# Kernel tuning notes

Hardware: AMD Instinct MI355X
Metric: run time of the kernel (lower is better)

Reference implementation:

```python
"""Hybrid streaming-encoder block: parallel head groups (Hymba-style) mixing a Mamba-2 SSD group
and a stick-breaking attention group, sandwich RMSNorm, dense SwiGLU channel mixer.

Inputs:  x (BATCH, SEQ, D_MODEL) float32 plus per-layer parameters stacked on a leading DEPTH axis.
Output:  (BATCH, SEQ, D_MODEL).
"""
import math
import jax, jax.numpy as jnp
from jax import lax
import numpy as np

D_MODEL = 1024
BATCH = 8
SEQ = 2048
DEPTH = 1

CHUNK = 64
Q_BLOCK = 128

SSD_HEADS = 8
SSD_HEAD_DIM = 64
D_SSD = SSD_HEADS * SSD_HEAD_DIM
SSD_GROUPS = 2
SSD_STATE = 128
CONV_WIDTH = 4
D_CONV = D_SSD + 2 * SSD_GROUPS * SSD_STATE

SB_HEADS = 8
SB_HEAD_DIM = 64
D_SB = SB_HEADS * SB_HEAD_DIM

D_MIX = D_SSD + D_SB
D_IN_PROJ = D_SSD + D_CONV + SSD_HEADS + 3 * D_SB

D_FF = int(math.ceil(8 * D_MODEL / 3 / 256) * 256)
EPS = 1e-6


def rms_norm(x, g):
    xf = x.astype(jnp.float32)
    y = xf * lax.rsqrt(jnp.mean(xf * xf, axis=-1, keepdims=True) + EPS)
    return (y * g.astype(jnp.float32)).astype(x.dtype)


def causal_depthwise_conv(u, w, b):
    k = w.shape[0]
    out = lax.conv_general_dilated(
        u, w[:, None, :].astype(u.dtype), window_strides=(1,), padding=[(k - 1, 0)],
        dimension_numbers=("NWC", "WIO", "NWC"), feature_group_count=u.shape[-1])
    return out + b.astype(u.dtype)


def segsum(a):
    t = a.shape[-1]
    cs = jnp.cumsum(a, axis=-1)
    diff = cs[..., :, None] - cs[..., None, :]
    mask = jnp.tril(jnp.ones((t, t), dtype=bool))
    return jnp.where(mask, diff, -jnp.inf)


def ssd_scan(xs, dt, a, bm, cm):
    b_, seq, n_heads, p = xs.shape
    g, n = bm.shape[-2:]
    r = n_heads // g
    c = seq // CHUNK
    x = (xs * dt[..., None]).reshape(b_, c, CHUNK, g, r, p)
    adt = (dt * a).reshape(b_, c, CHUNK, g, r).transpose(0, 3, 4, 1, 2)
    bc = bm.reshape(b_, c, CHUNK, g, n)
    cc = cm.reshape(b_, c, CHUNK, g, n)
    a_cs = jnp.cumsum(adt, axis=-1)
    decay_in = jnp.exp(segsum(adt))
    cb = jnp.einsum("bclgn,bcsgn->bgcls", cc, bc)
    y_diag = jnp.einsum("bgcls,bgrcls,bcsgrp->bclgrp", cb, decay_in, x)
    decay_states = jnp.exp(a_cs[..., -1:] - a_cs)
    chunk_states = jnp.einsum("bclgn,bgrcl,bclgrp->bcgrpn", bc, decay_states, x)
    chunk_decay = jnp.exp(a_cs[..., -1])

    def step(state, inp):
        s_c, d_c = inp
        return state * d_c[..., None, None] + s_c, state

    init = jnp.zeros_like(chunk_states[:, 0])
    _, prev = lax.scan(step, init, (jnp.moveaxis(chunk_states, 1, 0), jnp.moveaxis(chunk_decay, -1, 0)))
    prev = jnp.moveaxis(prev, 0, 1)
    y_off = jnp.einsum("bclgn,bcgrpn,bgrcl->bclgrp", cc, prev, jnp.exp(a_cs))
    return (y_diag + y_off).reshape(b_, seq, n_heads, p)


def stick_breaking_attention(q, k, v):
    seq, d = q.shape[2], q.shape[3]
    scale = 1.0 / math.sqrt(d)
    outs = []
    for i in range(seq // Q_BLOCK):
        start = i * Q_BLOCK
        end = start + Q_BLOCK
        kb = k[:, :, :end]
        vb = v[:, :, :end]
        z = jnp.einsum("bhqd,bhkd->bhqk", q[:, :, start:end], kb).astype(jnp.float32) * scale
        t_idx = start + jnp.arange(Q_BLOCK)
        s_idx = jnp.arange(end)
        strict = s_idx[None, :] < t_idx[:, None]
        log_1mb = jnp.where(strict, jax.nn.log_sigmoid(-z), 0.0)
        after = lax.cumsum(log_1mb, axis=3, reverse=True) - log_1mb
        w = jnp.where(strict, jnp.exp(jax.nn.log_sigmoid(z) + after), 0.0)
        outs.append(jnp.einsum("bhqk,bhkd->bhqd", w.astype(vb.dtype), vb))
    return jnp.concatenate(outs, axis=2)


def setup_inputs(seed: int = 0) -> dict:
    key = jax.random.key(seed)
    ks = jax.random.split(key, 20)
    f32 = jnp.float32

    def gain(k, n):
        return 1.0 + 0.02 * jax.random.normal(k, (DEPTH, n), f32)

    x = jax.random.normal(ks[0], (BATCH, SEQ, D_MODEL), f32)
    w_in = jax.random.normal(ks[1], (DEPTH, D_MODEL, D_IN_PROJ), f32) * D_MODEL ** -0.5
    conv_w = jax.random.normal(ks[2], (DEPTH, CONV_WIDTH, D_CONV), f32) * CONV_WIDTH ** -0.5
    conv_b = 0.02 * jax.random.normal(ks[3], (DEPTH, D_CONV), f32)
    dt0 = jnp.exp(jax.random.uniform(ks[4], (DEPTH, SSD_HEADS), f32, math.log(1e-3), math.log(1e-1)))
    dt_bias = dt0 + jnp.log(-jnp.expm1(-dt0))
    a_log = jnp.log(jax.random.uniform(ks[5], (DEPTH, SSD_HEADS), f32, 1.0, 16.0))
    d_skip = 1.0 + 0.1 * jax.random.normal(ks[6], (DEPTH, SSD_HEADS), f32)
    w_out = jax.random.normal(ks[7], (DEPTH, D_MIX, D_MODEL), f32) * D_MIX ** -0.5
    w_gate = jax.random.normal(ks[8], (DEPTH, D_MODEL, D_FF), f32) * D_MODEL ** -0.5
    w_up = jax.random.normal(ks[9], (DEPTH, D_MODEL, D_FF), f32) * D_MODEL ** -0.5
    w_down = jax.random.normal(ks[10], (DEPTH, D_FF, D_MODEL), f32) * D_FF ** -0.5
    return {
        "x": x,
        "pre_mix_gain": gain(ks[11], D_MODEL),
        "w_in": w_in,
        "conv_w": conv_w,
        "conv_b": conv_b,
        "dt_bias": dt_bias,
        "a_log": a_log,
        "d_skip": d_skip,
        "ssd_norm_gain": gain(ks[12], D_SSD),
        "sb_norm_gain": gain(ks[13], D_SB),
        "w_out": w_out,
        "post_mix_gain": gain(ks[14], D_MODEL),
        "pre_ffn_gain": gain(ks[15], D_MODEL),
        "w_gate": w_gate,
        "w_up": w_up,
        "w_down": w_down,
        "post_ffn_gain": gain(ks[16], D_MODEL),
    }


def reference(x, pre_mix_gain, w_in, conv_w, conv_b, dt_bias, a_log, d_skip, ssd_norm_gain,
              sb_norm_gain, w_out, post_mix_gain, pre_ffn_gain, w_gate, w_up, w_down, post_ffn_gain):
    b_, seq, _ = x.shape
    splits = np.cumsum([D_SSD, D_CONV, SSD_HEADS, D_SB, D_SB]).tolist()
    for layer in range(DEPTH):
        h = rms_norm(x, pre_mix_gain[layer])
        proj = h @ w_in[layer]
        z, xbc, dt_raw, q, k, v = jnp.split(proj, splits, axis=-1)

        xbc = jax.nn.silu(causal_depthwise_conv(xbc, conv_w[layer], conv_b[layer]))
        xs, bm, cm = jnp.split(xbc, [D_SSD, D_SSD + SSD_GROUPS * SSD_STATE], axis=-1)
        xs = xs.astype(jnp.float32).reshape(b_, seq, SSD_HEADS, SSD_HEAD_DIM)
        bm = bm.astype(jnp.float32).reshape(b_, seq, SSD_GROUPS, SSD_STATE)
        cm = cm.astype(jnp.float32).reshape(b_, seq, SSD_GROUPS, SSD_STATE)
        dt = jax.nn.softplus(dt_raw.astype(jnp.float32) + dt_bias[layer].astype(jnp.float32))
        a = -jnp.exp(a_log[layer].astype(jnp.float32))
        y = ssd_scan(xs, dt, a, bm, cm) + d_skip[layer].astype(jnp.float32)[:, None] * xs
        y = y.reshape(b_, seq, D_SSD) * jax.nn.silu(z.astype(jnp.float32))
        y = rms_norm(y.reshape(b_, seq, SSD_GROUPS, D_SSD // SSD_GROUPS),
                     ssd_norm_gain[layer].reshape(SSD_GROUPS, D_SSD // SSD_GROUPS))
        y_ssd = y.reshape(b_, seq, D_SSD).astype(x.dtype)

        def heads(t):
            return t.reshape(b_, seq, SB_HEADS, SB_HEAD_DIM).transpose(0, 2, 1, 3)
        o = stick_breaking_attention(heads(q), heads(k), heads(v)).transpose(0, 2, 1, 3)
        o = rms_norm(o, sb_norm_gain[layer].reshape(SB_HEADS, SB_HEAD_DIM))
        y_sb = o.reshape(b_, seq, D_SB).astype(x.dtype)

        mix = jnp.concatenate([y_ssd, y_sb], axis=-1) @ w_out[layer]
        x = x + rms_norm(mix, post_mix_gain[layer])

        h = rms_norm(x, pre_ffn_gain[layer])
        f = (jax.nn.silu(h @ w_gate[layer]) * (h @ w_up[layer])) @ w_down[layer]
        x = x + rms_norm(f, post_ffn_gain[layer])
    return x
```

## Files before the change

### kernel.hip

```cpp
#define REPMASK 0
#include <hip/hip_runtime.h>
#include <hip/hip_cooperative_groups.h>
#include <cstdio>
#include <cstdint>
namespace cg = cooperative_groups;
#ifndef REPMASK
#define REPMASK 0
#endif

constexpr int NB = 8, SEQ = 2048, DM = 1024, M = NB * SEQ;
constexpr int DIN = 3080;
constexpr int N1 = 3072;
constexpr int PZ = 0, PX = 512, PQ = 1536, PK = 2048, PV = 2560;
constexpr int DFF = 2816, N3 = 2 * DFF;
constexpr int NH = 8, HD = 64, NST = 128, CH = 64, NCH = SEQ / CH;
constexpr float EPS = 1e-6f;
constexpr float LOG2E = 1.4426950408889634f;
constexpr float QSCALE = 0.125f * LOG2E;

constexpr size_t MiB = 1u << 20;
constexpr size_t WS_W1 = 0, WS_W2 = 6 * MiB, WS_W3 = 8 * MiB, WS_W4 = 19 * MiB;
constexpr size_t WS_DT = 25 * MiB;
constexpr size_t WS_CD = 25 * MiB + 512 * 1024;
constexpr size_t WS_H = 26 * MiB;
constexpr size_t WS_PROJ = 58 * MiB;
constexpr size_t WS_CS = 154 * MiB;
constexpr size_t WS_XC = 186 * MiB;
constexpr size_t WS_CTL = 218 * MiB;
constexpr size_t WS_PB = 219 * MiB;
constexpr size_t WS_END = 251 * MiB;

constexpr int LDS_BYTES = 147456;
constexpr int NTHR = 512, NWAVES = 8;

#define LAS __attribute__((address_space(3)))
typedef unsigned short bf16;
typedef unsigned v4u __attribute__((ext_vector_type(4)));
typedef unsigned v2u __attribute__((ext_vector_type(2)));
typedef float v4f __attribute__((ext_vector_type(4)));
typedef float f32x16 __attribute__((ext_vector_type(16)));

__device__ __forceinline__ unsigned f2bf(float f) { unsigned u = __builtin_bit_cast(unsigned, f); return (u + 0x7fffu + ((u >> 16) & 1u)) >> 16; }
typedef float f32x2_t __attribute__((ext_vector_type(2)));
typedef __bf16 bf16x2_t __attribute__((ext_vector_type(2)));
__device__ __forceinline__ unsigned cvtpk(float lo, float hi) { f32x2_t v = {lo, hi}; bf16x2_t b = __builtin_convertvector(v, bf16x2_t); return __builtin_bit_cast(unsigned, b); }
__device__ __forceinline__ unsigned pk2(float lo, float hi) { return cvtpk(lo, hi); }
__device__ __forceinline__ void wt8(void* p, unsigned lo, unsigned hi) { __hip_atomic_store((unsigned long long*)p, (unsigned long long)lo | ((unsigned long long)hi << 32), __ATOMIC_RELAXED, __HIP_MEMORY_SCOPE_AGENT); }
__device__ __forceinline__ __amdgpu_buffer_rsrc_t wt_rsrc(void* base, unsigned bytes) { return __builtin_amdgcn_make_buffer_rsrc(base, 0, (int)bytes, 0x00020000); }
__device__ __forceinline__ void wt16(__amdgpu_buffer_rsrc_t r, unsigned byte_off, v4u v) { __builtin_amdgcn_raw_buffer_store_b128(v, r, (int)byte_off, 0, 16); }
__device__ __forceinline__ float bf2f(unsigned b) { return __builtin_bit_cast(float, b << 16); }
__device__ __forceinline__ float bflo(unsigned w) { return __builtin_bit_cast(float, w << 16); }
__device__ __forceinline__ float bfhi(unsigned w) { return __builtin_bit_cast(float, w & 0xffff0000u); }
__device__ __forceinline__ float wave_sum(float v) {
#pragma unroll
    for (int o = 1; o < 64; o <<= 1) v += __shfl_xor(v, o);
    return v;
}
__device__ __forceinline__ float siluf(float v) { return v / (1.f + __expf(-v)); }
__device__ __forceinline__ float silu_fast(float v) { return v * __builtin_amdgcn_rcpf(1.f + __builtin_amdgcn_exp2f(-LOG2E * v)); }
__device__ __forceinline__ float softplusf(float v) { return fmaxf(v, 0.f) + log1pf(__expf(-fabsf(v))); }

namespace pg8 {
#define PG8_LAS __attribute__((address_space(3)))
typedef unsigned short bf16_t;
typedef short bf16x8 __attribute__((ext_vector_type(8)));
typedef float f32x4 __attribute__((ext_vector_type(4)));
typedef unsigned u32x4 __attribute__((ext_vector_type(4)));
constexpr int BM = 256, BK = 64, HALF = 128, HTB = HALF * BK * 2  , STAGE_BYTES = 8 * HTB, NXCD = 8, WGM = 8;

__host__ __device__ __forceinline__ int lds_byte(int r, int c) { const int st = (r >> 4) * 2 + (c >> 5), rr = r & 15, cc = c & 31, ob = rr * 64 + cc * 2; return st * 1024 + (ob ^ (((ob >> 9) & 1) << 5)); }
__host__ __device__ __forceinline__ void stage_rc(int b, int& R, int& C) { const int st = b / 1024, sb = b % 1024, swz = sb ^ (((sb >> 9) & 1) << 5); R = (st >> 1) * 16 + swz / 64; C = (st & 1) * 32 + (swz % 64) / 2; }
__host__ __device__ __forceinline__ int perm32(int rho) { const int n = rho >> 4, i = rho & 15; return 8 * (i >> 2) + 4 * n + (i & 3); }

struct Unit { int pm, pn; };
struct Gemm { const bf16_t* A; const bf16_t* Bt; int M, N, K; };

struct StaticOrder {
    int nM, nN, nwg, G, c;
    __host__ __device__ void init(int M, int N, int G_, int c_) { nM = M / BM; nN = N / BM; nwg = nM * nN; G = G_; c = c_; }
    __host__ __device__ bool next(int i, Unit& u) const {
        const long L = (long)i * G + c; if (L >= nwg) return false;
        int wgid = (int)L; { const int q = nwg / NXCD, r = nwg % NXCD, xcd = wgid % NXCD, off = wgid / NXCD; wgid = (xcd < r ? xcd * (q + 1) : r * (q + 1) + (xcd - r) * q) + off; }
        const int nig = WGM * nN, gid = wgid / nig, fm = gid * WGM, gsz = (nM - fm) < WGM ? (nM - fm) : WGM;
        u.pm = fm + ((wgid % nig) % gsz); u.pn = (wgid % nig) / gsz; return true;
    }
    __device__ __forceinline__ void a_ready(const Unit&) const {}
    __device__ __forceinline__ void done(const Unit&) const {}
};

__device__ __forceinline__ unsigned cvt_pk_bf16(float lo, float hi) { unsigned r; asm volatile("v_cvt_pk_bf16_f32 %0, %1, %2" : "=v"(r) : "v"(lo), "v"(hi)); return r; }
template <class Epi, class Sched, bool ALIGN_EPI = false, bool SP2 = false>
__device__ __forceinline__ void gemm_phase(PG8_LAS unsigned char* lds, const Gemm g, const Sched& S, const Epi& E) {
    const int tid = threadIdx.x, wid = __builtin_amdgcn_readfirstlane(tid >> 6), lane = tid & 63, wr = wid >> 2, wc = wid & 3, fr = lane & 15, fq = lane >> 4;
    const int K = g.K, nt = K / BK;
    unsigned voffA[2], voffB[2];
#pragma unroll
    for (int i = 0; i < 2; ++i) { int R, C; stage_rc(tid * 16 + i * 8192, R, C); const int Rb = Epi::PERM ? ((R & ~31) + perm32(R & 31)) : R;
        voffA[i] = (unsigned)(R * K + C) * 2u; voffB[i] = (unsigned)(Rb * K + C) * 2u; }
    const size_t kstep = (size_t)(BK * 2);
    const size_t hstep = (size_t)HALF * K * 2;
    const size_t tstep = 2 * hstep;
    const unsigned ldsw = (unsigned)wid * 1024u;
    const int aoff = lds_byte(wr * 64 + fr, fq * 8), boff = lds_byte(wc * 32 + fr, fq * 8);
#define PG8_SA(b, h) (((b) * 2 + (h)) * HTB)
#define PG8_SB(b, h) ((4 + (b) * 2 + (h)) * HTB)
#define PG8_STAGE(bufoff, gbase, voff) do { _Pragma("unroll") for (int _i = 0; _i < 2; ++_i) \
        __builtin_amdgcn_global_load_lds((const unsigned*)((const char*)(gbase) + (voff)[_i]), (PG8_LAS unsigned*)(lds + (bufoff) + ldsw + _i * 8192), 16, 0, 0); } while (0)
#define PG8_LDA(dst, b, h) do { _Pragma("unroll") for (int m = 0; m < 4; ++m) _Pragma("unroll") for (int k = 0; k < 2; ++k) dst[m][k] = *(const PG8_LAS bf16x8*)(lds + PG8_SA(b, h) + aoff + m * 2048 + k * 1024); } while (0)
#define PG8_LDB(dst, b, h) do { _Pragma("unroll") for (int n = 0; n < 2; ++n) _Pragma("unroll") for (int k = 0; k < 2; ++k) dst[n][k] = *(const PG8_LAS bf16x8*)(lds + PG8_SB(b, h) + boff + n * 2048 + k * 1024); } while (0)
#define PG8_MMA(ai, bj, At, Bt) do { __builtin_amdgcn_s_setprio(1); _Pragma("unroll") for (int m = 0; m < 4; ++m) _Pragma("unroll") for (int n = 0; n < 2; ++n) _Pragma("unroll") for (int k = 0; k < 2; ++k) \
// ... 587 lines not shown
        int cur = 0, it = 0;
        for (int pj = npair - 1; pj >= 0; --pj, ++it) {
            if (pj > 0) { const size_t t = (size_t)(pj - 1) * 128 * N1;
                kr0 = *(const v4u*)(kg + t); vr0 = *(const v4u*)(kg + t + (PV - PK)); kr1 = *(const v4u*)(kg2 + t); vr1 = *(const v4u*)(kg2 + t + (PV - PK)); }
            LAS unsigned char* bh = lds + cur * (2 * AT_BUF); LAS unsigned char* bl = bh + AT_BUF;
            if (!wdone) {
                attn_tile<false>(bh, bh + AT_KBYTES, qf, o0, o1, carry, qrel, l32, hh, vbase0, vbase1);
                if (__builtin_amdgcn_ballot_w64(carry >= 3.5527137e-15f) != 0ull)
                    attn_tile<false>(bl, bl + AT_KBYTES, qf, o0, o1, carry, qrel, l32, hh, vbase0, vbase1);
                wdone = __builtin_amdgcn_ballot_w64(carry >= 3.5527137e-15f) == 0ull;
            }
            if (lane == 0) dflag[(it & 1) * 8 + w] = wdone ? 1u : 0u;
            if (pj > 0) { LAS unsigned char* nb = lds + (cur ^ 1) * (2 * AT_BUF);
                *(LAS v4u*)(nb + AT_BUF + kwoff) = kr0; *(LAS v4u*)(nb + AT_BUF + vwoff) = vr0; *(LAS v4u*)(nb + kwoff) = kr1; *(LAS v4u*)(nb + vwoff) = vr1; }
            __syncthreads();
            cur ^= 1;
            const v4u f0 = *(const LAS v4u*)(dflag + (it & 1) * 8), f1 = *(const LAS v4u*)(dflag + (it & 1) * 8 + 4);
            if (__builtin_amdgcn_readfirstlane((f0.x & f0.y & f0.z & f0.w) & (f1.x & f1.y & f1.z & f1.w)) != 0u) break;
        }
    }
    float ss = 0.f;
#pragma unroll
    for (int i = 0; i < 16; ++i) ss += o0[i] * o0[i] + o1[i] * o1[i];
    ss += __shfl_xor(ss, 32);
    const float rstd = rsqrtf(ss * (1.f / 64.f) + EPS);
    bf16* yp = YC + (rowbase + q0 + l32) * 1024 + 512 + h * 64 + 4 * hh;
    const float* gp = a.sb_norm_gain + h * 64 + 4 * hh;
#pragma unroll
    for (int g = 0; g < 4; ++g) {
        const v4f g0 = *(const v4f*)(gp + 8 * g), g1 = *(const v4f*)(gp + 32 + 8 * g);
        v2u s0, s1;
        s0.x = pk2(o0[4 * g] * rstd * g0.x, o0[4 * g + 1] * rstd * g0.y); s0.y = pk2(o0[4 * g + 2] * rstd * g0.z, o0[4 * g + 3] * rstd * g0.w);
        s1.x = pk2(o1[4 * g] * rstd * g1.x, o1[4 * g + 1] * rstd * g1.y); s1.y = pk2(o1[4 * g + 2] * rstd * g1.z, o1[4 * g + 3] * rstd * g1.w);
        *(v2u*)(yp + 8 * g) = s0; *(v2u*)(yp + 32 + 8 * g) = s1;
    }
}

__device__ __forceinline__ void phase_attn(const Args& a, LAS unsigned char* lds) {
    for (int pid = blockIdx.x; pid < 256; pid += gridDim.x) {
        int bh, qp;
        if (gridDim.x == 256) { const int xcd = pid & 7, j = pid >> 3; bh = xcd * 8 + (j >> 2); qp = j & 3; }
        else { bh = pid >> 2; qp = pid & 3; }
        attn_unit(a, lds, bh >> 3, bh & 7, 7 - qp);
        attn_unit(a, lds, bh >> 3, bh & 7, qp);
    }
}

constexpr int SD_DT = 0, SD_ACS = 1024, SD_WB = 2048, SD_X = 4096, SD_XS = 576, SD_B = 40960, SD_BS = 320, SD_C = 61440, SD_Z = 81920, SD_ZS = 528;

__device__ __forceinline__ float ssd_dt_load(const Args& a, int b, int c, int g) {
    const int tid = threadIdx.x;
    if (tid >= 256) return 0.f;
    return ((const float*)(a.ws + WS_DT))[((size_t)b * SEQ + 64 * c + (tid & 63)) * 8 + 4 * g + (tid >> 6)];
}
template <bool S1>
__device__ __forceinline__ void ssd_dt(const Args& a, LAS unsigned char* lds, int b, int c, int g, float dtraw) {
    const int tid = threadIdx.x, lane = tid & 63;
    if (tid < 256) {
        const int hl = tid >> 6, h = 4 * g + hl;
        const float dtv = softplusf(dtraw + a.dt_bias[h]);
        float cs = dtv * (-__expf(a.a_log[h]));
#pragma unroll
        for (int o = 1; o < 64; o <<= 1) { const float t = __shfl_up(cs, o); if (lane >= o) cs += t; }
        ((LAS float*)(lds + SD_DT))[hl * 64 + lane] = dtv;
        ((LAS float*)(lds + SD_ACS))[hl * 64 + lane] = cs;
        if (S1) {
            const float tot = __shfl(cs, 63);
            ((LAS float*)(lds + SD_WB))[hl * 64 + lane] = __expf(tot - cs) * dtv;
            if (lane == 63) ((float*)(a.ws + WS_CD))[((size_t)b * NCH + c) * 8 + h] = __expf(tot);
        }
    }
}

struct ConvIn { unsigned halo[3]; unsigned vin[32]; };
__device__ __forceinline__ void ssd_conv_load(const Args& a, ConvIn& r, int b, int c, int th, int col) {
    const bf16* PROJ = (const bf16*)(a.ws + WS_PROJ);
    const int t0 = 64 * c + 32 * th;
    const bf16* src = PROJ + ((size_t)b * SEQ + t0) * N1 + PX + col;
#pragma unroll
    for (int j = 0; j < 3; ++j) { unsigned v = 0u; if (t0 - 3 + j >= 0) v = *(const unsigned*)(src + (ptrdiff_t)(j - 3) * N1); r.halo[j] = v; }
#pragma unroll
    for (int i = 0; i < 32; ++i) r.vin[i] = *(const unsigned*)(src + (size_t)i * N1);
}
template <bool SCALE, bool LDSOUT = true, bool GOUT = false>
__device__ __forceinline__ void ssd_conv_compute(const Args& a, const ConvIn& r, LAS unsigned char* dst, int dstride, int th, int col, const LAS float* wsc, bf16* gdst = nullptr) {
    float w0[4], w1[4];
#pragma unroll
    for (int j = 0; j < 4; ++j) { w0[j] = a.conv_w[j * 1024 + col]; w1[j] = a.conv_w[j * 1024 + col + 1]; }
    const float b0 = a.conv_b[col], b1 = a.conv_b[col + 1];
    float u0[3], u1[3];
#pragma unroll
    for (int j = 0; j < 3; ++j) { u0[j] = bflo(r.halo[j]); u1[j] = bfhi(r.halo[j]); }
    bf16* gp = GOUT ? gdst + (size_t)(32 * th) * 1024 : nullptr;
#pragma unroll
    for (int i = 0; i < 32; ++i) {
        const unsigned v = r.vin[i];
        const float c0 = bflo(v), c1 = bfhi(v);
        float y0 = b0 + w0[0] * u0[0] + w0[1] * u0[1] + w0[2] * u0[2] + w0[3] * c0;
        float y1 = b1 + w1[0] * u1[0] + w1[1] * u1[1] + w1[2] * u1[2] + w1[3] * c1;
        u0[0] = u0[1]; u0[1] = u0[2]; u0[2] = c0; u1[0] = u1[1]; u1[1] = u1[2]; u1[2] = c1;
        y0 = silu_fast(y0); y1 = silu_fast(y1);
        if (GOUT) { *(unsigned*)gp = pk2(y0, y1); gp += 1024; asm volatile("" : "+v"(gp)); }
        if (SCALE) { const float s = wsc[32 * th + i]; y0 *= s; y1 *= s; }
        if (LDSOUT) *(LAS unsigned*)(dst + (32 * th + i) * dstride) = pk2(y0, y1);
    }
}

__device__ __forceinline__ bf16x8v tr_pair(LAS const unsigned char* p, int rowstride4) {
    const v4i16 lo = __builtin_amdgcn_ds_read_tr16_b64_v4i16((LAS v4i16*)p);
    const v4i16 hi = __builtin_amdgcn_ds_read_tr16_b64_v4i16((LAS v4i16*)(p + rowstride4));
    return __builtin_shufflevector(lo, hi, 0, 1, 2, 3, 4, 5, 6, 7);
}

__device__ __forceinline__ void phase_ssd_s1(const Args& a, LAS unsigned char* lds) {
    const int tid = threadIdx.x, lane = tid & 63, w = __builtin_amdgcn_readfirstlane(tid >> 6), l32 = lane & 31, hh = lane >> 5;
    const int hl = w >> 1, half = w & 1;
    const int gi = (lane >> 4) & 1, q4 = (lane & 15) >> 2, pp = lane & 3;
    bf16* CS = (bf16*)(a.ws + WS_CS);
    ConvIn cin; float dtraw = 0.f;
    const int cp = tid & 255, th = tid >> 8;
    bf16* XC = (bf16*)(a.ws + WS_XC);
#define S1_COL(G) (cp < 128 ? 256 * (G) + 2 * cp : (cp < 192 ? 512 + 128 * (G) + 2 * (cp - 128) : 768 + 128 * (G) + 2 * (cp - 192)))
    if (blockIdx.x < NB * NCH * 2) { const int it0 = blockIdx.x, g0 = it0 & 1, c0 = (it0 >> 1) & (NCH - 1), b0 = it0 >> 6;
        ssd_conv_load(a, cin, b0, c0, th, S1_COL(g0));
        dtraw = ssd_dt_load(a, b0, c0, g0); }
    for (int item = blockIdx.x; item < NB * NCH * 2; item += gridDim.x) {
        const int g = item & 1, c = (item >> 1) & (NCH - 1), b = item >> 6;
        const int ccol = S1_COL(g);
        __syncthreads();
        ssd_dt<true>(a, lds, b, c, g, dtraw);
        __syncthreads();
        { bf16* gdst = XC + ((size_t)b * SEQ + 64 * c) * 1024 + ccol;
          if (cp < 128) ssd_conv_compute<true, true, true>(a, cin, lds + SD_X + 4 * cp, SD_XS, th, ccol, (const LAS float*)(lds + SD_WB) + (cp >> 5) * 64, gdst);
          else if (cp < 192) ssd_conv_compute<false, true, true>(a, cin, lds + SD_B + 4 * (cp - 128), SD_BS, th, ccol, nullptr, gdst);
          else ssd_conv_compute<false, false, true>(a, cin, lds, 0, th, ccol, nullptr, gdst); }
        __syncthreads();
        { const int itn = item + gridDim.x;
          if (itn < NB * NCH * 2) { const int gn = itn & 1, cn = (itn >> 1) & (NCH - 1), bn = itn >> 6;
              ssd_conv_load(a, cin, bn, cn, th, S1_COL(gn));
              dtraw = ssd_dt_load(a, bn, cn, gn); } }
        f32x16 acc[2][2];
#pragma unroll
        for (int i = 0; i < 16; ++i) { acc[0][0][i] = 0.f; acc[0][1][i] = 0.f; acc[1][0][i] = 0.f; acc[1][1][i] = 0.f; }
#pragma unroll
        for (int s = 0; s < 4; ++s) {
            const int l0 = 16 * s + 8 * hh + q4;
            bf16x8v af[2], bfr[2];
#pragma unroll
            for (int nb = 0; nb < 2; ++nb) af[nb] = tr_pair(lds + SD_B + l0 * SD_BS + (32 * (2 * half + nb) + 16 * gi + 4 * pp) * 2, 4 * SD_BS);
#pragma unroll
            for (int pb = 0; pb < 2; ++pb) bfr[pb] = tr_pair(lds + SD_X + l0 * SD_XS + (64 * hl + 32 * pb + 16 * gi + 4 * pp) * 2, 4 * SD_XS);
#pragma unroll
            for (int nb = 0; nb < 2; ++nb)
#pragma unroll
                for (int pb = 0; pb < 2; ++pb) acc[nb][pb] = MFMA32(bfr[pb], af[nb], acc[nb][pb]);
        }
        bf16* dst = CS + ((((size_t)b * NCH + c) * 8 + 4 * g + hl) * 64) * 128;
#pragma unroll
        for (int nb = 0; nb < 2; ++nb)
#pragma unroll
            for (int pb = 0; pb < 2; ++pb)
#pragma unroll
                for (int i = 0; i < 16; ++i) { const int p = 32 * pb + (i & 3) + 8 * (i >> 2) + 4 * hh; dst[p * 128 + 32 * (2 * half + nb) + l32] = (bf16)f2bf(acc[nb][pb][i]); }
    }
}
#undef S1_COL

__device__ __forceinline__ void phase_ssd_s2(const Args& a) {
    const bf16* CS = (const bf16*)(a.ws + WS_CS); const float* CD = (const float*)(a.ws + WS_CD);
    for (int gid = blockIdx.x * NTHR + threadIdx.x; gid < 64 * 2048; gid += gridDim.x * NTHR) {
        const int bh = gid >> 11, e4 = gid & 2047, b = bh >> 3, h = bh & 7;
        const v2u* p = (const v2u*)(CS + (((size_t)b * NCH) * 8 + h) * 8192) + e4;
        const float* cd = CD + (size_t)b * NCH * 8 + h;
        v2u* o = (v2u*)((bf16*)(a.ws + WS_PB) + (((size_t)b * NCH) * 8 + h) * 8192) + e4;
        v4f st = {0.f, 0.f, 0.f, 0.f};
        for (int c0 = 0; c0 < NCH; c0 += 16) {
            v2u v[16]; float d[16];
#pragma unroll
            for (int j = 0; j < 16; ++j) { v[j] = p[(size_t)(c0 + j) * 16384]; d[j] = cd[(c0 + j) * 8]; }
#pragma unroll
            for (int j = 0; j < 16; ++j) { v2u w2; w2.x = cvtpk(st.x, st.y); w2.y = cvtpk(st.z, st.w); wt8(o + (size_t)(c0 + j) * 16384, w2.x, w2.y);
                const v4f vv = {bflo(v[j].x), bfhi(v[j].x), bflo(v[j].y), bfhi(v[j].y)}; st = st * d[j] + vv; }
        }
    }
}

__device__ __forceinline__ void phase_ssd_s3(const Args& a, LAS unsigned char* lds) {
    const int tid = threadIdx.x, lane = tid & 63, w = __builtin_amdgcn_readfirstlane(tid >> 6), l32 = lane & 31, hh = lane >> 5;
    const int hl = w >> 1, half = w & 1;
    const int gi = (lane >> 4) & 1, q4 = (lane & 15) >> 2, pp = lane & 3;
    const bf16* PROJ = (const bf16*)(a.ws + WS_PROJ); bf16* YC = (bf16*)(a.ws + WS_H);
    for (int item = blockIdx.x; item < NB * NCH * 2; item += gridDim.x) {
        const int g = item & 1, c = (item >> 1) & (NCH - 1), b = item >> 6, h = 4 * g + hl;
        const size_t m0 = (size_t)b * SEQ + 64 * c;
        __syncthreads();
        bf16x8v pvf[8][2];
        { const bf16* pvb = (const bf16*)(a.ws + WS_PB) + ((((size_t)b * NCH + c) * 8 + h) * 64 + l32) * 128 + 8 * hh;
#pragma unroll
          for (int s = 0; s < 8; ++s) { pvf[s][0] = *(const bf16x8v*)(pvb + 16 * s); pvf[s][1] = *(const bf16x8v*)(pvb + 32 * 128 + 16 * s); } }
        v4u zr[4], xr[4], br[2], cr[2];
        {
            const bf16* XCm = (const bf16*)(a.ws + WS_XC) + m0 * 1024;
#pragma unroll
            for (int i = 0; i < 4; ++i) { const int id = tid + 512 * i, row = id >> 5, ck = id & 31; xr[i] = *(const v4u*)(XCm + (size_t)row * 1024 + 256 * g + 8 * ck);
                zr[i] = *(const v4u*)(PROJ + (m0 + row) * N1 + PZ + 256 * g + 8 * ck); }
#pragma unroll
            for (int i = 0; i < 2; ++i) { const int id = tid + 512 * i, row = id >> 4, ck = id & 15; br[i] = *(const v4u*)(XCm + (size_t)row * 1024 + 512 + 128 * g + 8 * ck); cr[i] = *(const v4u*)(XCm + (size_t)row * 1024 + 768 + 128 * g + 8 * ck); }
            ssd_dt<false>(a, lds, b, c, g, ssd_dt_load(a, b, c, g));
#pragma unroll
            for (int i = 0; i < 4; ++i) { const int id = tid + 512 * i, row = id >> 5, ck = id & 31; *(LAS v4u*)(lds + SD_X + row * SD_XS + 16 * ck) = xr[i]; *(LAS v4u*)(lds + SD_Z + row * SD_ZS + 16 * ck) = zr[i]; }
#pragma unroll
            for (int i = 0; i < 2; ++i) { const int id = tid + 512 * i, row = id >> 4, ck = id & 15; *(LAS v4u*)(lds + SD_B + row * SD_BS + 16 * ck) = br[i]; *(LAS v4u*)(lds + SD_C + row * SD_BS + 16 * ck) = cr[i]; }
        }
        __syncthreads();
        const int lcol = 32 * half + l32;
        bf16x8v cf[8];
        f32x16 yo[2], yd[2];
#pragma unroll
        for (int i = 0; i < 16; ++i) { yo[0][i] = 0.f; yo[1][i] = 0.f; yd[0][i] = 0.f; yd[1][i] = 0.f; }
#pragma unroll
        for (int s = 0; s < 8; ++s) {
            cf[s] = *(LAS const bf16x8v*)(lds + SD_C + lcol * SD_BS + (16 * s + 8 * hh) * 2);
            yo[0] = MFMA32(pvf[s][0], cf[s], yo[0]); yo[1] = MFMA32(pvf[s][1], cf[s], yo[1]);
        }
        const float acs_l = ((const LAS float*)(lds + SD_ACS))[hl * 64 + lcol];
#pragma unroll
        for (int sb = 0; sb < 2; ++sb) {
            if (sb <= half) {
                f32x16 cb;
#pragma unroll
                for (int i = 0; i < 16; ++i) cb[i] = 0.f;
#pragma unroll
                for (int s = 0; s < 8; ++s) { const bf16x8v bfrag = *(LAS const bf16x8v*)(lds + SD_B + (32 * sb + l32) * SD_BS + (16 * s + 8 * hh) * 2); cb = MFMA32(bfrag, cf[s], cb); }
                float mv[16];
#pragma unroll
                for (int gq = 0; gq < 4; ++gq) {
                    const v4f as4 = *(const LAS v4f*)(lds + SD_ACS + (hl * 64 + 32 * sb + 8 * gq + 4 * hh) * 4), dt4 = *(const LAS v4f*)(lds + SD_DT + (hl * 64 + 32 * sb + 8 * gq + 4 * hh) * 4);
#pragma unroll
                    for (int j = 0; j < 4; ++j) { const int srow = 32 * sb + 8 * gq + 4 * hh + j;
                        const float dec = __expf(fminf(acs_l - as4[j], 0.f)) * dt4[j];
                        mv[4 * gq + j] = (srow <= lcol) ? cb[4 * gq + j] * dec : 0.f; }
                }
#pragma unroll
                for (int k2 = 0; k2 < 2; ++k2) {
                    v4u pk; pk.x = cvtpk(mv[8 * k2], mv[8 * k2 + 1]); pk.y = cvtpk(mv[8 * k2 + 2], mv[8 * k2 + 3]); pk.z = cvtpk(mv[8 * k2 + 4], mv[8 * k2 + 5]); pk.w = cvtpk(mv[8 * k2 + 6], mv[8 * k2 + 7]);
                    const bf16x8v mf = __builtin_bit_cast(bf16x8v, pk);
#pragma unroll
                    for (int pb = 0; pb < 2; ++pb) {
                        const bf16x8v xf = tr_pair(lds + SD_X + (32 * sb + 16 * k2 + 4 * hh + q4) * SD_XS + (64 * hl + 32 * pb + 16 * gi + 4 * pp) * 2, 8 * SD_XS);
                        yd[pb] = MFMA32(xf, mf, yd[pb]);
                    }
                }
            }
        }
        const float eal = __expf(acs_l), dsk = a.d_skip[h];
        float y[2][16]; float ss = 0.f;
#pragma unroll
        for (int pb = 0; pb < 2; ++pb)
#pragma unroll
            for (int gq = 0; gq < 4; ++gq) {
                const int ch = 64 * hl + 32 * pb + 8 * gq + 4 * hh;
                const v2u xv = *(const LAS v2u*)(lds + SD_X + lcol * SD_XS + ch * 2), zv = *(const LAS v2u*)(lds + SD_Z + lcol * SD_ZS + ch * 2);
                const float xs[4] = {bflo(xv.x), bfhi(xv.x), bflo(xv.y), bfhi(xv.y)}, zs[4] = {bflo(zv.x), bfhi(zv.x), bflo(zv.y), bfhi(zv.y)};
#pragma unroll
                for (int j = 0; j < 4; ++j) { float t = yd[pb][4 * gq + j] + yo[pb][4 * gq + j] * eal + dsk * xs[j]; t *= silu_fast(zs[j]); y[pb][4 * gq + j] = t; ss += t * t; }
            }
        ss += __shfl_xor(ss, 32);
        if (hh == 0) ((LAS float*)(lds + SD_WB))[hl * 64 + lcol] = ss;
        __syncthreads();
        const LAS float* sred = (const LAS float*)(lds + SD_WB);
        const float tot = (sred[lcol] + sred[64 + lcol]) + (sred[128 + lcol] + sred[192 + lcol]);
        const float rstd = rsqrtf(tot * (1.f / 256.f) + EPS);
        bf16* yp = YC + (m0 + lcol) * 1024 + 256 * g + 64 * hl + 4 * hh;
        const float* gp = a.ssd_norm_gain + 256 * g + 64 * hl + 4 * hh;
#pragma unroll
        for (int pb = 0; pb < 2; ++pb)
#pragma unroll
            for (int gq = 0; gq < 4; ++gq) {
                const v4f gn = *(const v4f*)(gp + 32 * pb + 8 * gq);
                v2u o; o.x = pk2(y[pb][4 * gq] * rstd * gn.x, y[pb][4 * gq + 1] * rstd * gn.y); o.y = pk2(y[pb][4 * gq + 2] * rstd * gn.z, y[pb][4 * gq + 3] * rstd * gn.w);
                *(v2u*)(yp + 32 * pb + 8 * gq) = o;
            }
    }
}

__device__ __forceinline__ void phase_norm1(const Args& a) {
    const int lane = threadIdx.x & 63, wave = threadIdx.x >> 6, gw = blockIdx.x * NWAVES + wave, NGW = gridDim.x * NWAVES;
    const bf16* MIX = (const bf16*)(a.ws + WS_PROJ); bf16* H = (bf16*)(a.ws + WS_H);
    v4f g1[4], g2[4];
#pragma unroll
    for (int j = 0; j < 4; ++j) { g1[j] = ((const v4f*)a.post_mix_gain)[lane + 64 * j]; g2[j] = ((const v4f*)a.pre_ffn_gain)[lane + 64 * j]; }
    v2u mv[4], mvn[4]; v4f xv[4], xvn[4];
    if (gw < M) {
#pragma unroll
        for (int j = 0; j < 4; ++j) { mv[j] = ((const v2u*)(MIX + (size_t)gw * DM))[lane + 64 * j]; xv[j] = ((const v4f*)(a.x + (size_t)gw * DM))[lane + 64 * j]; }
// ... 40 lines not shown
            for (int j = 0; j < 4; ++j) { fvn[j] = ((const v2u*)(F + (size_t)mn * DM))[lane + 64 * j]; xvn[j] = ((const v4f*)(a.out + (size_t)mn * DM))[lane + 64 * j]; }
        }
        v4f* orow = (v4f*)(a.out + (size_t)m * DM) + lane;
        v4f v[4]; float s = 0.f;
#pragma unroll
        for (int j = 0; j < 4; ++j) { v[j] = (v4f){bflo(fv[j].x), bfhi(fv[j].x), bflo(fv[j].y), bfhi(fv[j].y)}; s += (v[j].x * v[j].x + v[j].y * v[j].y) + (v[j].z * v[j].z + v[j].w * v[j].w); }
        const float rstd = rsqrtf(wave_sum(s) * (1.f / DM) + EPS);
#pragma unroll
        for (int j = 0; j < 4; ++j) orow[64 * j] = xv[j] + v[j] * rstd * g1[j];
#pragma unroll
        for (int j = 0; j < 4; ++j) { fv[j] = fvn[j]; xv[j] = xvn[j]; }
    }
}

#define XB_TMO      128
#define XB_XCNT(j)  (256  + 64 * (j))
#define XB_XSUB(j)  (1280 + 64 * (j))
#define XB_XGEN(j)  (2304 + 64 * (j))
#define XB_TOP      3328
#define XB_TOPGEN   3392
#define XCD_BAR_WORDS 3456
#define XB_SPIN_CAP (1u << 18)

__device__ __forceinline__ unsigned xb_ld(unsigned* p)              { return __hip_atomic_load(p, __ATOMIC_RELAXED, __HIP_MEMORY_SCOPE_AGENT); }
__device__ __forceinline__ unsigned xb_add(unsigned* p, unsigned v) { return __hip_atomic_fetch_add(p, v, __ATOMIC_RELAXED, __HIP_MEMORY_SCOPE_AGENT); }
__device__ __forceinline__ unsigned xb_xcc_id() { return (unsigned)__builtin_amdgcn_s_getreg((3 << 11) | 20) & 0xFu; }
#define XB_SPIN(cond, bar) do { unsigned _sp = 0; while (cond) { __builtin_amdgcn_s_sleep(1); \
    if ((++_sp & 255u) == 0u) { if (xb_ld(&(bar)[XB_TMO])) break; if (_sp > XB_SPIN_CAP) { atomicAdd(&(bar)[XB_TMO], 1u); break; } } } } while (0)

struct XcdBarrier {
    unsigned* bar; unsigned x;
    volatile LAS unsigned* st;
};

__device__ __forceinline__ XcdBarrier xcd_barrier_post(unsigned* bar, volatile LAS unsigned* st) {
    XcdBarrier b; b.bar = bar; b.x = xb_xcc_id(); b.st = st;
    if (threadIdx.x == 0) (void)xb_add(&bar[XB_XCNT(b.x)], 1u);
    return b;
}
__device__ __forceinline__ void xcd_barrier_complete(unsigned* bar, unsigned x, unsigned& nloc, unsigned& nx) {
    const unsigned G = gridDim.x * gridDim.y * gridDim.z;
    unsigned sum, cnt, mine, sp = 0u;
    for (;;) {
        sum = 0u; cnt = 0u; mine = 0u;
#pragma unroll
        for (unsigned j = 0; j < 16; ++j) { const unsigned c = xb_ld(&bar[XB_XCNT(j)]); sum += c; cnt += (c > 0u) ? 1u : 0u; mine = (j == x) ? c : mine; }
        if (sum == G) break;
        __builtin_amdgcn_s_sleep(1);
        if ((++sp & 255u) == 0u) { if (xb_ld(&bar[XB_TMO])) break; if (sp > XB_SPIN_CAP) { atomicAdd(&bar[XB_TMO], 1u); break; } }
    }
    nloc = mine > 0u ? mine : 1u; nx = cnt > 0u ? cnt : 1u;
}

__device__ __forceinline__ void xcd_barrier(const XcdBarrier& b) {
    asm volatile("s_waitcnt vmcnt(0)" ::: "memory");
    __syncthreads();
    if (threadIdx.x == 0) {
        unsigned* bar = b.bar;
        __builtin_amdgcn_s_waitcnt(0);
        unsigned nloc = b.st[0], nx = b.st[1];
        if (nloc == 0u) { xcd_barrier_complete(bar, b.x, nloc, nx); b.st[0] = nloc; b.st[1] = nx; }
        const unsigned old = xb_add(&bar[XB_XSUB(b.x)], 1u);
        const unsigned gen = old / nloc;
        if (old + 1u == (gen + 1u) * nloc) {
            __builtin_amdgcn_fence(__ATOMIC_RELEASE, "agent");
            asm volatile("s_waitcnt vmcnt(0)" ::: "memory");
            const unsigned og = xb_add(&bar[XB_TOP], 1u);
            const unsigned tg = og / nx;
            if (og + 1u == (tg + 1u) * nx) xb_add(&bar[XB_TOPGEN], 1u);
            else XB_SPIN(xb_ld(&bar[XB_TOPGEN]) == tg, bar);
            __builtin_amdgcn_fence(__ATOMIC_ACQUIRE, "agent");
            xb_add(&bar[XB_XGEN(b.x)], 1u);
            asm volatile("s_waitcnt vmcnt(0)" ::: "memory");
        } else {
            XB_SPIN(xb_ld(&bar[XB_XGEN(b.x)]) == gen, bar);
            __builtin_amdgcn_fence(__ATOMIC_ACQUIRE, "agent");
            asm volatile("s_waitcnt vmcnt(0)" ::: "memory");
        }
    }
    __syncthreads();
}


constexpr int NPHASE = 10;
__global__ void __launch_bounds__(NTHR, 2) fwd(Args a) {
    extern __shared__ __attribute__((aligned(16))) unsigned char lds_raw[];
    LAS unsigned char* lds = (LAS unsigned char*)lds_raw;
    const int lo = a.ph_lo, hi = a.ph_hi;
#ifndef REPMASK
#define REPMASK 0
#endif
#define REP(k) for (int _r = 0; _r < (((REPMASK) >> (k)) & 1) + 1; ++_r)
#define IN(k) (lo <= (k) && (k) < hi)
#define SEAM(k) do { if (IN(k) && IN((k) + 1)) xcd_barrier(bar); } while (0)
    unsigned char* ws = a.ws;
    volatile LAS unsigned* misc = (volatile LAS unsigned*)(lds + 131072);
    if (threadIdx.x < 2) misc[threadIdx.x] = 0u;
    __syncthreads();
    XcdBarrier bar = xcd_barrier_post((unsigned*)(ws + WS_CTL), misc);
    if ((REPMASK) & 16384) { for (int i = 0; i < 10; ++i) xcd_barrier(bar); }
    const bool defer_w4 = (gridDim.x == 256) && lo == 0 && hi > 7;
    if (IN(0)) REP(0) { phase_p0(a, lds, defer_w4); __syncthreads(); }
    SEAM(0);
    if (IN(1)) REP(1) { pg8::Gemm g{(const bf16*)(ws + WS_H), (const bf16*)(ws + WS_W1), M, N1, DM}; pg8::StaticOrder S; S.init(M, N1, gridDim.x, blockIdx.x);
        pg8::EpiProj E{(bf16*)(ws + WS_PROJ)}; pg8::gemm_phase<pg8::EpiProj, pg8::StaticOrder, true, true>(lds, g, S, E); }
    SEAM(1);
    if (IN(2)) REP(2) { phase_ssd_s1(a, lds); }
    SEAM(2);
    if (IN(3)) REP(3) { phase_ssd_s2(a); }
    SEAM(3);
    if (IN(4)) { REP(10) { phase_ssd_s3(a, lds); __syncthreads(); } REP(11) { phase_attn(a, lds); __syncthreads(); } }
    SEAM(4);
    const bool fuse_n1 = (gridDim.x == 256) && lo <= 5 && hi > 7;
    if (IN(5)) { pg8::Gemm g{(const bf16*)(ws + WS_H), (const bf16*)(ws + WS_W2), M, DM, DM}; pg8::StaticOrder S; S.init(M, DM, gridDim.x, blockIdx.x);
        if (fuse_n1) {
            pg8::EpiRmsResRms E{a.x, (bf16*)(ws + WS_CS), (bf16*)(ws + WS_PB), a.post_mix_gain, a.pre_ffn_gain, (float*)(ws + WS_CTL + 65536 + 262144), (unsigned*)(ws + WS_CTL + 32768), (float*)(ws + WS_CTL + 65536 + 524288), (unsigned*)(ws + WS_CTL + 49152)};
            pg8::gemm_phase<pg8::EpiRmsResRms, pg8::StaticOrder, false, true>(lds, g, S, E);
        } else {
            pg8::EpiBf16 E{(bf16*)(ws + WS_PROJ), DM}; pg8::gemm_phase<pg8::EpiBf16, pg8::StaticOrder, true, true>(lds, g, S, E);
        }
    }
    if (!fuse_n1) {
    SEAM(5);
    if (IN(6)) REP(6) { phase_norm1(a); }
    }
    SEAM(6);
    if (IN(7)) REP(7) { pg8::Gemm g{(const bf16*)(ws + (fuse_n1 ? WS_PB : WS_H)), (const bf16*)(ws + WS_W3), M, N3, DM}; pg8::StaticOrder S; S.init(M, N3, gridDim.x, blockIdx.x);
        pg8::EpiSwiglu E{(bf16*)(ws + WS_PROJ)}; pg8::gemm_phase<pg8::EpiSwiglu, pg8::StaticOrder, true, true>(lds, g, S, E);
        if (defer_w4) { __syncthreads(); phase_w4(a, lds); } }
    SEAM(7);
    if (IN(8)) { pg8::Gemm g{(const bf16*)(ws + WS_PROJ), (const bf16*)(ws + WS_W4), M, DM, DFF}; pg8::StaticOrder S; S.init(M, DM, gridDim.x, blockIdx.x);
        if (gridDim.x == 256 && hi > 9 && lo <= 5) {
            pg8::EpiRmsRes E{(const bf16*)(ws + WS_CS), a.out, a.post_ffn_gain, (float*)(ws + WS_CTL + 65536), (unsigned*)(ws + WS_CTL + 16384)};
            pg8::gemm_phase<pg8::EpiRmsRes, pg8::StaticOrder, false, true>(lds, g, S, E);
        } else {
            pg8::EpiBf16 E{(bf16*)(ws + WS_CS), DM}; pg8::gemm_phase<pg8::EpiBf16, pg8::StaticOrder, true, true>(lds, g, S, E);
            SEAM(8);
            if (IN(9)) { phase_norm2(a); }
        }
    }
#undef IN
#undef SEAM
}

#ifndef N_LAUNCHES
#define N_LAUNCHES 1
#endif
extern "C" void kernel_launch(void* const* d_in, const int* in_sizes, int n_in, void* d_out, int out_size, void* d_ws, size_t ws_size, hipStream_t stream) {
    static int grid = 0;
    if (grid == 0) {
        if (n_in != 17 || out_size != M * DM || ws_size < WS_END) { fprintf(stderr, "kernel_launch: unexpected problem (n_in %d out %d ws %zu)\n", n_in, out_size, ws_size); grid = -1; return; }
        int dev = 0, cus = 0, per_cu = 0;
        hipGetDevice(&dev); hipDeviceGetAttribute(&cus, hipDeviceAttributeMultiprocessorCount, dev);
        if (hipFuncSetAttribute((const void*)fwd, hipFuncAttributeMaxDynamicSharedMemorySize, LDS_BYTES) != hipSuccess) { fprintf(stderr, "kernel_launch: hipFuncSetAttribute failed\n"); grid = -1; return; }
        if (hipOccupancyMaxActiveBlocksPerMultiprocessor(&per_cu, (const void*)fwd, NTHR, LDS_BYTES) != hipSuccess || per_cu < 1) { fprintf(stderr, "kernel_launch: occupancy query says %d blocks per CU\n", per_cu); per_cu = 1; }
        (void)hipGetLastError();
        grid = cus;
    }
    if (grid < 0) return;
    if (hipMemsetAsync((char*)d_ws + WS_CTL, 0, 65536, stream) != hipSuccess) { fprintf(stderr, "kernel_launch: memset failed\n"); return; }
    Args a{};
    const float** ap = (const float**)&a;
    for (int i = 0; i < 17; ++i) ap[i] = (const float*)d_in[i];
    a.out = (float*)d_out; a.ws = (unsigned char*)d_ws;
#if N_LAUNCHES == 1
    a.ph_lo = 0; a.ph_hi = NPHASE;
    void* args[] = {&a};
    hipError_t e = hipLaunchCooperativeKernel((const void*)fwd, dim3(grid), dim3(NTHR), args, LDS_BYTES, stream);
    if (e != hipSuccess) fprintf(stderr, "cooperative launch failed: %s (grid %d)\n", hipGetErrorString(e), grid);
#else
    for (int ph = 0; ph < NPHASE; ++ph) { a.ph_lo = ph; a.ph_hi = ph + 1; hipLaunchKernelGGL(fwd, dim3(grid), dim3(NTHR), LDS_BYTES, stream, a); }
#endif
}
```

Measured before the change: 559.7 us.

## Partition SSD work per XCD group with local barriers and recompute conv

Remaps the SSD chunk items so that each group of 32 blocks sharing an XCD (blockIdx mod 8) handles one contiguous set of batch/head data. When every group is confirmed to sit on its own XCD, the seams between the projection GEMM, the SSD stages and attention use a per-group barrier instead of the device-wide one. It also drops the global XC buffer: stage 1 no longer writes the conv output to memory, and stage 3 recomputes the causal conv from the projection. The aim is to cut global synchronisation cost and memory traffic. The trade-off is extra conv arithmetic in stage 3, and correctness depends on the GEMM tile order lining up with the per-group data split. The spin barrier also gives up after a timeout.

```diff
diff --git a/kernel.hip b/kernel.hip
--- a/kernel.hip
+++ b/kernel.hip
@@ -25,7 +25,6 @@
 constexpr size_t WS_H = 26 * MiB;
 constexpr size_t WS_PROJ = 58 * MiB;
 constexpr size_t WS_CS = 154 * MiB;
-constexpr size_t WS_XC = 186 * MiB;
 constexpr size_t WS_CTL = 218 * MiB;
 constexpr size_t WS_PB = 219 * MiB;
 constexpr size_t WS_END = 251 * MiB;
@@ -779,8 +778,8 @@
 #pragma unroll
     for (int i = 0; i < 32; ++i) r.vin[i] = *(const unsigned*)(src + (size_t)i * N1);
 }
-template <bool SCALE, bool LDSOUT = true, bool GOUT = false>
-__device__ __forceinline__ void ssd_conv_compute(const Args& a, const ConvIn& r, LAS unsigned char* dst, int dstride, int th, int col, const LAS float* wsc, bf16* gdst = nullptr) {
+template <bool SCALE>
+__device__ __forceinline__ void ssd_conv_compute(const Args& a, const ConvIn& r, LAS unsigned char* dst, int dstride, int th, int col, const LAS float* wsc) {
     float w0[4], w1[4];
 #pragma unroll
     for (int j = 0; j < 4; ++j) { w0[j] = a.conv_w[j * 1024 + col]; w1[j] = a.conv_w[j * 1024 + col + 1]; }
@@ -788,7 +787,6 @@
     float u0[3], u1[3];
 #pragma unroll
     for (int j = 0; j < 3; ++j) { u0[j] = bflo(r.halo[j]); u1[j] = bfhi(r.halo[j]); }
-    bf16* gp = GOUT ? gdst + (size_t)(32 * th) * 1024 : nullptr;
 #pragma unroll
     for (int i = 0; i < 32; ++i) {
         const unsigned v = r.vin[i];
@@ -797,9 +795,8 @@
         float y1 = b1 + w1[0] * u1[0] + w1[1] * u1[1] + w1[2] * u1[2] + w1[3] * c1;
         u0[0] = u0[1]; u0[1] = u0[2]; u0[2] = c0; u1[0] = u1[1]; u1[1] = u1[2]; u1[2] = c1;
         y0 = silu_fast(y0); y1 = silu_fast(y1);
-        if (GOUT) { *(unsigned*)gp = pk2(y0, y1); gp += 1024; asm volatile("" : "+v"(gp)); }
         if (SCALE) { const float s = wsc[32 * th + i]; y0 *= s; y1 *= s; }
-        if (LDSOUT) *(LAS unsigned*)(dst + (32 * th + i) * dstride) = pk2(y0, y1);
+        *(LAS unsigned*)(dst + (32 * th + i) * dstride) = pk2(y0, y1);
     }
 }
 
@@ -809,32 +806,31 @@
     return __builtin_shufflevector(lo, hi, 0, 1, 2, 3, 4, 5, 6, 7);
 }
 
+__device__ __forceinline__ int ssd_item(int item);
 __device__ __forceinline__ void phase_ssd_s1(const Args& a, LAS unsigned char* lds) {
     const int tid = threadIdx.x, lane = tid & 63, w = __builtin_amdgcn_readfirstlane(tid >> 6), l32 = lane & 31, hh = lane >> 5;
     const int hl = w >> 1, half = w & 1;
     const int gi = (lane >> 4) & 1, q4 = (lane & 15) >> 2, pp = lane & 3;
     bf16* CS = (bf16*)(a.ws + WS_CS);
     ConvIn cin; float dtraw = 0.f;
-    const int cp = tid & 255, th = tid >> 8;
-    bf16* XC = (bf16*)(a.ws + WS_XC);
-#define S1_COL(G) (cp < 128 ? 256 * (G) + 2 * cp : (cp < 192 ? 512 + 128 * (G) + 2 * (cp - 128) : 768 + 128 * (G) + 2 * (cp - 192)))
-    if (blockIdx.x < NB * NCH * 2) { const int it0 = blockIdx.x, g0 = it0 & 1, c0 = (it0 >> 1) & (NCH - 1), b0 = it0 >> 6;
-        ssd_conv_load(a, cin, b0, c0, th, S1_COL(g0));
+    const int cp = tid % 192, th = tid / 192;
+    if (blockIdx.x < NB * NCH * 2) { const int it0 = ssd_item(blockIdx.x), g0 = it0 & 1, c0 = (it0 >> 1) & (NCH - 1), b0 = it0 >> 6;
+        if (tid < 384) ssd_conv_load(a, cin, b0, c0, th, cp < 128 ? 256 * g0 + 2 * cp : 512 + 128 * g0 + 2 * (cp - 128));
         dtraw = ssd_dt_load(a, b0, c0, g0); }
     for (int item = blockIdx.x; item < NB * NCH * 2; item += gridDim.x) {
-        const int g = item & 1, c = (item >> 1) & (NCH - 1), b = item >> 6;
-        const int ccol = S1_COL(g);
+        const int it2 = ssd_item(item), g = it2 & 1, c = (it2 >> 1) & (NCH - 1), b = it2 >> 6;
+        const int ccol = cp < 128 ? 256 * g + 2 * cp : 512 + 128 * g + 2 * (cp - 128);
         __syncthreads();
         ssd_dt<true>(a, lds, b, c, g, dtraw);
         __syncthreads();
-        { bf16* gdst = XC + ((size_t)b * SEQ + 64 * c) * 1024 + ccol;
-          if (cp < 128) ssd_conv_compute<true, true, true>(a, cin, lds + SD_X + 4 * cp, SD_XS, th, ccol, (const LAS float*)(lds + SD_WB) + (cp >> 5) * 64, gdst);
-          else if (cp < 192) ssd_conv_compute<false, true, true>(a, cin, lds + SD_B + 4 * (cp - 128), SD_BS, th, ccol, nullptr, gdst);
-          else ssd_conv_compute<false, false, true>(a, cin, lds, 0, th, ccol, nullptr, gdst); }
+        if (tid < 384) {
+            if (cp < 128) ssd_conv_compute<true>(a, cin, lds + SD_X + 4 * cp, SD_XS, th, ccol, (const LAS float*)(lds + SD_WB) + (cp >> 5) * 64);
+            else ssd_conv_compute<false>(a, cin, lds + SD_B + 4 * (cp - 128), SD_BS, th, ccol, nullptr);
+        }
         __syncthreads();
         { const int itn = item + gridDim.x;
-          if (itn < NB * NCH * 2) { const int gn = itn & 1, cn = (itn >> 1) & (NCH - 1), bn = itn >> 6;
-              ssd_conv_load(a, cin, bn, cn, th, S1_COL(gn));
+          if (itn < NB * NCH * 2) { const int in2 = ssd_item(itn), gn = in2 & 1, cn = (in2 >> 1) & (NCH - 1), bn = in2 >> 6;
+              if (tid < 384) ssd_conv_load(a, cin, bn, cn, th, cp < 128 ? 256 * gn + 2 * cp : 512 + 128 * gn + 2 * (cp - 128));
               dtraw = ssd_dt_load(a, bn, cn, gn); } }
         f32x16 acc[2][2];
 #pragma unroll
@@ -861,12 +857,13 @@
                 for (int i = 0; i < 16; ++i) { const int p = 32 * pb + (i & 3) + 8 * (i >> 2) + 4 * hh; dst[p * 128 + 32 * (2 * half + nb) + l32] = (bf16)f2bf(acc[nb][pb][i]); }
     }
 }
-#undef S1_COL
 
 __device__ __forceinline__ void phase_ssd_s2(const Args& a) {
     const bf16* CS = (const bf16*)(a.ws + WS_CS); const float* CD = (const float*)(a.ws + WS_CD);
     for (int gid = blockIdx.x * NTHR + threadIdx.x; gid < 64 * 2048; gid += gridDim.x * NTHR) {
-        const int bh = gid >> 11, e4 = gid & 2047, b = bh >> 3, h = bh & 7;
+        int bh = gid >> 11, e4 = gid & 2047;
+        if (gridDim.x == 256) { const int blk = gid >> 9, grp = blk & 7, j = blk >> 3; bh = grp * 8 + (j >> 2); e4 = (j & 3) * 512 + (gid & 511); }
+        const int b = bh >> 3, h = bh & 7;
         const v2u* p = (const v2u*)(CS + (((size_t)b * NCH) * 8 + h) * 8192) + e4;
         const float* cd = CD + (size_t)b * NCH * 8 + h;
         v2u* o = (v2u*)((bf16*)(a.ws + WS_PB) + (((size_t)b * NCH) * 8 + h) * 8192) + e4;
@@ -888,26 +885,25 @@
     const int gi = (lane >> 4) & 1, q4 = (lane & 15) >> 2, pp = lane & 3;
     const bf16* PROJ = (const bf16*)(a.ws + WS_PROJ); bf16* YC = (bf16*)(a.ws + WS_H);
     for (int item = blockIdx.x; item < NB * NCH * 2; item += gridDim.x) {
-        const int g = item & 1, c = (item >> 1) & (NCH - 1), b = item >> 6, h = 4 * g + hl;
+        const int it2 = ssd_item(item), g = it2 & 1, c = (it2 >> 1) & (NCH - 1), b = it2 >> 6, h = 4 * g + hl;
         const size_t m0 = (size_t)b * SEQ + 64 * c;
         __syncthreads();
         bf16x8v pvf[8][2];
         { const bf16* pvb = (const bf16*)(a.ws + WS_PB) + ((((size_t)b * NCH + c) * 8 + h) * 64 + l32) * 128 + 8 * hh;
 #pragma unroll
           for (int s = 0; s < 8; ++s) { pvf[s][0] = *(const bf16x8v*)(pvb + 16 * s); pvf[s][1] = *(const bf16x8v*)(pvb + 32 * 128 + 16 * s); } }
-        v4u zr[4], xr[4], br[2], cr[2];
+        ConvIn cin; v4u zr[4];
         {
-            const bf16* XCm = (const bf16*)(a.ws + WS_XC) + m0 * 1024;
-#pragma unroll
-            for (int i = 0; i < 4; ++i) { const int id = tid + 512 * i, row = id >> 5, ck = id & 31; xr[i] = *(const v4u*)(XCm + (size_t)row * 1024 + 256 * g + 8 * ck);
-                zr[i] = *(const v4u*)(PROJ + (m0 + row) * N1 + PZ + 256 * g + 8 * ck); }
-#pragma unroll
-            for (int i = 0; i < 2; ++i) { const int id = tid + 512 * i, row = id >> 4, ck = id & 15; br[i] = *(const v4u*)(XCm + (size_t)row * 1024 + 512 + 128 * g + 8 * ck); cr[i] = *(const v4u*)(XCm + (size_t)row * 1024 + 768 + 128 * g + 8 * ck); }
+            const int cp = tid & 255, th = tid >> 8;
+            const int ccol = cp < 128 ? 256 * g + 2 * cp : (cp < 192 ? 512 + 128 * g + 2 * (cp - 128) : 768 + 128 * g + 2 * (cp - 192));
+            ssd_conv_load(a, cin, b, c, th, ccol);
+#pragma unroll
+            for (int i = 0; i < 4; ++i) { const int id = tid + 512 * i, row = id >> 5, ck = id & 31; zr[i] = *(const v4u*)(PROJ + (m0 + row) * N1 + PZ + 256 * g + 8 * ck); }
             ssd_dt<false>(a, lds, b, c, g, ssd_dt_load(a, b, c, g));
-#pragma unroll
-            for (int i = 0; i < 4; ++i) { const int id = tid + 512 * i, row = id >> 5, ck = id & 31; *(LAS v4u*)(lds + SD_X + row * SD_XS + 16 * ck) = xr[i]; *(LAS v4u*)(lds + SD_Z + row * SD_ZS + 16 * ck) = zr[i]; }
-#pragma unroll
-            for (int i = 0; i < 2; ++i) { const int id = tid + 512 * i, row = id >> 4, ck = id & 15; *(LAS v4u*)(lds + SD_B + row * SD_BS + 16 * ck) = br[i]; *(LAS v4u*)(lds + SD_C + row * SD_BS + 16 * ck) = cr[i]; }
+            LAS unsigned char* cdst = cp < 128 ? lds + SD_X + 4 * cp : (cp < 192 ? lds + SD_B + 4 * (cp - 128) : lds + SD_C + 4 * (cp - 192));
+            ssd_conv_compute<false>(a, cin, cdst, cp < 128 ? SD_XS : SD_BS, th, ccol, nullptr);
+#pragma unroll
+            for (int i = 0; i < 4; ++i) { const int id = tid + 512 * i, row = id >> 5, ck = id & 31; *(LAS v4u*)(lds + SD_Z + row * SD_ZS + 16 * ck) = zr[i]; }
         }
         __syncthreads();
         const int lcol = 32 * half + l32;
@@ -1114,6 +1110,26 @@
 }
 
 
+__device__ __forceinline__ int ssd_item(int item) {
+    if (gridDim.x != 256) return item;
+    const int blk = item & 255, k = item >> 8, grp = blk & 7, j = blk >> 3;
+    return (grp << 6) | (j + 32 * k);
+}
+#define XL_SUB(g) (3472 + 16 * (g))
+#define XL_GEN(g) (3600 + 16 * (g))
+#define XL_MASK(g) (3456 + (g))
+__device__ __forceinline__ void local_barrier(unsigned* ctl, int g) {
+    asm volatile("s_waitcnt vmcnt(0)" ::: "memory");
+    __syncthreads();
+    if (threadIdx.x == 0) {
+        const unsigned old = xb_add(&ctl[XL_SUB(g)], 1u), gen = old / 32u;
+        if (old + 1u == (gen + 1u) * 32u) xb_add(&ctl[XL_GEN(g)], 1u);
+        else { unsigned sp = 0u; while (xb_ld(&ctl[XL_GEN(g)]) == gen) { __builtin_amdgcn_s_sleep(1); if (++sp > (1u << 22)) break; } }
+        __builtin_amdgcn_fence(__ATOMIC_ACQUIRE, "agent");
+        asm volatile("s_waitcnt vmcnt(0)" ::: "memory");
+    }
+    __syncthreads();
+}
 constexpr int NPHASE = 10;
 __global__ void __launch_bounds__(NTHR, 2) fwd(Args a) {
     extern __shared__ __attribute__((aligned(16))) unsigned char lds_raw[];
@@ -1130,19 +1146,29 @@
     if (threadIdx.x < 2) misc[threadIdx.x] = 0u;
     __syncthreads();
     XcdBarrier bar = xcd_barrier_post((unsigned*)(ws + WS_CTL), misc);
+    unsigned* ctlw = (unsigned*)(ws + WS_CTL);
+    if (threadIdx.x == 0) __hip_atomic_fetch_or(&ctlw[XL_MASK(blockIdx.x & 7)], 1u << bar.x, __ATOMIC_RELAXED, __HIP_MEMORY_SCOPE_AGENT);
     if ((REPMASK) & 16384) { for (int i = 0; i < 10; ++i) xcd_barrier(bar); }
     const bool defer_w4 = (gridDim.x == 256) && lo == 0 && hi > 7;
     if (IN(0)) REP(0) { phase_p0(a, lds, defer_w4); __syncthreads(); }
     SEAM(0);
+    bool colo = false;
+    if ((gridDim.x == 256) && lo == 0 && hi > 5) {
+        unsigned seen = 0u; colo = true;
+#pragma unroll
+        for (int g8 = 0; g8 < 8; ++g8) { const unsigned mk = xb_ld(&ctlw[XL_MASK(g8)]); colo = colo && mk != 0u && (mk & (mk - 1u)) == 0u && (seen & mk) == 0u; seen |= mk; }
+        colo = __builtin_amdgcn_readfirstlane(colo ? 1 : 0) != 0;
+    }
+#define SEAM_L(k) do { if (IN(k) && IN((k) + 1)) { if (colo) local_barrier(ctlw, blockIdx.x & 7); else xcd_barrier(bar); } } while (0)
     if (IN(1)) REP(1) { pg8::Gemm g{(const bf16*)(ws + WS_H), (const bf16*)(ws + WS_W1), M, N1, DM}; pg8::StaticOrder S; S.init(M, N1, gridDim.x, blockIdx.x);
         pg8::EpiProj E{(bf16*)(ws + WS_PROJ)}; pg8::gemm_phase<pg8::EpiProj, pg8::StaticOrder, true, true>(lds, g, S, E); }
-    SEAM(1);
+    SEAM_L(1);
     if (IN(2)) REP(2) { phase_ssd_s1(a, lds); }
-    SEAM(2);
+    SEAM_L(2);
     if (IN(3)) REP(3) { phase_ssd_s2(a); }
-    SEAM(3);
+    SEAM_L(3);
     if (IN(4)) { REP(10) { phase_ssd_s3(a, lds); __syncthreads(); } REP(11) { phase_attn(a, lds); __syncthreads(); } }
-    SEAM(4);
+    SEAM_L(4);
     const bool fuse_n1 = (gridDim.x == 256) && lo <= 5 && hi > 7;
     if (IN(5)) { pg8::Gemm g{(const bf16*)(ws + WS_H), (const bf16*)(ws + WS_W2), M, DM, DM}; pg8::StaticOrder S; S.init(M, DM, gridDim.x, blockIdx.x);
         if (fuse_n1) {
```

Result: faster. 545.7 us (-2.5%).
